# Performance work log

Measured on AMD Instinct MI355X. Metric: run time of the kernel, lower is better.

The kernel has to match this reference:

```python
"""Two layers of a hybrid parallel-branch backbone for a diffusion / flow-matching generator.

Inputs:
  x      (BATCH, SEQ, D_MODEL)      noisy latent tokens on a flattened grid of width GRID_W
  c      (BATCH, D_MODEL)           per-sample conditioning vector (timestep + pooled condition)
  ctx    (BATCH, CTX_LEN, D_MODEL)  context tokens, an un-noised prefix sharing the trunk weights
  c_ctx  (D_MODEL,)                 learned constant modulation vector for context tokens
  per-layer parameters stacked on a leading DEPTH axis.
Output:
  (BATCH, SEQ, D_MODEL) latent stream after DEPTH layers.

Each layer: adaLN(RMSNorm(.)) -> ONE combined input projection whose columns are split among
  A: differential attention (4 heads, QK-norm, 2-D axial rotary on latent tokens)
  B: FNet-style 2-D Fourier mixing per channel group (+ per-group linear map)
  C: gMLP spatial gating unit over 128-token chunks (bidirectional, per head group)
each branch times SiLU(gate path), projected to D_MODEL, merged by per-channel sigmoid gates
computed from the input, then ONE output projection and an adaLN-gated residual.
"""
import math
import jax, jax.numpy as jnp
from jax import lax

D_MODEL = 1024
BATCH = 2
SEQ = 8192
DEPTH = 2

CTX_LEN = 256
GRID_W = 64

A_HEADS = 4
A_QK_DIM = 64
A_V_DIM = 2 * A_QK_DIM
A_WIDTH = A_HEADS * A_V_DIM
B_GROUPS = 4
B_GROUP_DIM = 64
B_WIDTH = B_GROUPS * B_GROUP_DIM
C_GROUPS = 4
C_GROUP_DIM = 64
C_WIDTH = C_GROUPS * C_GROUP_DIM
CHUNK = 128

N_BRANCH = 3
Q_BLOCK = 128
ROPE_BASE = 10000.0
AXIS_DIM = A_QK_DIM // 2
EPS = 1e-6

OFF_Q = 0
OFF_K = OFF_Q + A_WIDTH
OFF_V = OFF_K + A_WIDTH
OFF_F = OFF_V + A_WIDTH
OFF_U = OFF_F + B_WIDTH
OFF_VC = OFF_U + C_WIDTH
OFF_GATE = OFF_VC + C_WIDTH
GATE_WIDTH = A_WIDTH + B_WIDTH + C_WIDTH
OFF_MERGE = OFF_GATE + GATE_WIDTH
IN_WIDTH = OFF_MERGE + N_BRANCH * D_MODEL


def rms_norm(x, g):
    xf = x.astype(jnp.float32)
    y = xf * lax.rsqrt(jnp.mean(xf * xf, axis=-1, keepdims=True) + EPS)
    return (y * g.astype(jnp.float32)).astype(x.dtype)


def axial_rope_tables(n_tok):
    n_rows = n_tok // GRID_W
    row = jnp.repeat(jnp.arange(n_rows), GRID_W).astype(jnp.float32)
    col = jnp.tile(jnp.arange(GRID_W), n_rows).astype(jnp.float32)
    freqs = ROPE_BASE ** (-jnp.arange(0, AXIS_DIM, 2, dtype=jnp.float32) / AXIS_DIM)
    ang_r = row[:, None] * freqs
    ang_c = col[:, None] * freqs
    ang = jnp.concatenate([ang_r, ang_r, ang_c, ang_c], axis=-1)
    return jnp.cos(ang), jnp.sin(ang)


def rotate_half_axial(x):
    xs = x.reshape(x.shape[:-1] + (2, 2, AXIS_DIM // 2))
    x1, x2 = xs[..., 0, :], xs[..., 1, :]
    return jnp.stack([-x2, x1], axis=-2).reshape(x.shape)


def apply_rope(t, cos, sin):
    cos = cos[None, :, None, None, :].astype(t.dtype)
    sin = sin[None, :, None, None, :].astype(t.dtype)
    return t * cos + rotate_half_axial(t) * sin


def diff_attend(q, k, v, lam):
    s = jnp.einsum('bqhcd,bkhcd->bhcqk', q, k).astype(jnp.float32) * (A_QK_DIM ** -0.5)
    a = jax.nn.softmax(s, axis=-1)
    w = a[:, :, 0] - lam * a[:, :, 1]
    return jnp.einsum('bhqk,bkhe->bqhe', w.astype(v.dtype), v)


def blocked_latent_attention(q, k, v, lam):
    b, n = q.shape[:2]
    qb = q.reshape(b, n // Q_BLOCK, Q_BLOCK, A_HEADS, 2, A_QK_DIM).swapaxes(0, 1)
    ob = lax.map(lambda blk: diff_attend(blk, k, v, lam), qb)
    return ob.swapaxes(0, 1).reshape(b, n, A_HEADS, A_V_DIM)


def fourier_mix(f, w_f, b_f):
    b, n, _ = f.shape
    fg = f.reshape(b, n, B_GROUPS, B_GROUP_DIM).astype(jnp.float32)
    fr = jnp.fft.fft2(fg, axes=(1, 3), norm="ortho").real.astype(f.dtype)
    y = jnp.einsum('bngc,gcd->bngd', fr, w_f) + b_f
    return y.reshape(b, n, B_WIDTH)


def chunk_sgu(u, vc, ln_g, ln_b, w_s, b_s):
    b, n, _ = vc.shape
    vf = vc.astype(jnp.float32)
    mu = jnp.mean(vf, axis=-1, keepdims=True)
    var = jnp.mean(jnp.square(vf - mu), axis=-1, keepdims=True)
    vn = ((vf - mu) * lax.rsqrt(var + EPS) * ln_g.astype(jnp.float32)
          + ln_b.astype(jnp.float32)).astype(vc.dtype)
    vn = vn.reshape(b, n // CHUNK, CHUNK, C_GROUPS, C_GROUP_DIM)
    s = jnp.einsum('gpq,bnqgc->bnpgc', w_s, vn) + b_s.T[:, :, None]
    return u * s.reshape(b, n, C_WIDTH)


def merge_branches(p, o_a, w_f, b_f, ln_g, ln_b, w_s, b_s, w_br_a, w_br_b, w_br_c, w_out):
    o_b = fourier_mix(p[..., OFF_F:OFF_U], w_f, b_f)
    o_c = chunk_sgu(p[..., OFF_U:OFF_VC], p[..., OFF_VC:OFF_GATE], ln_g, ln_b, w_s, b_s)
    gate = jax.nn.silu(p[..., OFF_GATE:OFF_MERGE])
    ya = (o_a * gate[..., :A_WIDTH]) @ w_br_a
    yb = (o_b * gate[..., A_WIDTH:A_WIDTH + B_WIDTH]) @ w_br_b
    yc = (o_c * gate[..., A_WIDTH + B_WIDTH:]) @ w_br_c
    m = jax.nn.sigmoid(p[..., OFF_MERGE:])
    y = (m[..., :D_MODEL] * ya + m[..., D_MODEL:2 * D_MODEL] * yb
         + m[..., 2 * D_MODEL:] * yc)
    return y @ w_out


def setup_inputs(seed: int = 0) -> dict:
    key = jax.random.key(seed)
    ks = jax.random.split(key, 28)
    L, D = DEPTH, D_MODEL

    def nrm(k, shape, scale):
        return jax.random.normal(k, shape, jnp.float32) * scale

    return {
        "x": nrm(ks[0], (BATCH, SEQ, D), 1.0),
        "c": nrm(ks[1], (BATCH, D), 1.0),
        "ctx": nrm(ks[2], (BATCH, CTX_LEN, D), 1.0),
        "c_ctx": nrm(ks[3], (D,), 1.0),
        "w_ada": nrm(ks[4], (L, D, 3 * D), 0.5 * D ** -0.5),
        "b_ada": nrm(ks[5], (L, 3 * D), 0.02),
        "g_norm": 1.0 + nrm(ks[6], (L, D), 0.02),
        "w_in": nrm(ks[7], (L, D, IN_WIDTH), D ** -0.5),
        "g_q": 1.0 + nrm(ks[8], (L, A_QK_DIM), 0.02),
        "g_k": 1.0 + nrm(ks[9], (L, A_QK_DIM), 0.02),
        "lam_q1": nrm(ks[10], (L, A_QK_DIM), 0.1),
        "lam_k1": nrm(ks[11], (L, A_QK_DIM), 0.1),
        "lam_q2": nrm(ks[12], (L, A_QK_DIM), 0.1),
        "lam_k2": nrm(ks[13], (L, A_QK_DIM), 0.1),
        "g_sub": 1.0 + nrm(ks[14], (L, A_V_DIM), 0.02),
        "w_f": nrm(ks[15], (L, B_GROUPS, B_GROUP_DIM, B_GROUP_DIM), B_GROUP_DIM ** -0.5),
        "b_f": nrm(ks[16], (L, B_GROUPS, B_GROUP_DIM), 0.02),
        "ln_g": 1.0 + nrm(ks[17], (L, C_WIDTH), 0.02),
        "ln_b": nrm(ks[18], (L, C_WIDTH), 0.02),
        "w_s": nrm(ks[19], (L, C_GROUPS, CHUNK, CHUNK), CHUNK ** -0.5),
        "b_s": 1.0 + nrm(ks[20], (L, C_GROUPS, CHUNK), 0.02),
        "w_br_a": nrm(ks[21], (L, A_WIDTH, D), A_WIDTH ** -0.5),
        "w_br_b": nrm(ks[22], (L, B_WIDTH, D), B_WIDTH ** -0.5),
        "w_br_c": nrm(ks[23], (L, C_WIDTH, D), C_WIDTH ** -0.5),
        "w_out": nrm(ks[24], (L, D, D), D ** -0.5),
    }


def reference(x, c, ctx, c_ctx, w_ada, b_ada, g_norm, w_in, g_q, g_k,
              lam_q1, lam_k1, lam_q2, lam_k2, g_sub, w_f, b_f, ln_g, ln_b,
              w_s, b_s, w_br_a, w_br_b, w_br_c, w_out):
    b, n, _ = x.shape
    n_ctx = ctx.shape[1]
    cos, sin = axial_rope_tables(n)
    for l in range(DEPTH):
        last = l == DEPTH - 1
        lam_init = 0.8 - 0.6 * math.exp(-0.3 * l)
        lam = (jnp.exp(jnp.sum(lam_q1[l].astype(jnp.float32) * lam_k1[l].astype(jnp.float32)))
               - jnp.exp(jnp.sum(lam_q2[l].astype(jnp.float32) * lam_k2[l].astype(jnp.float32)))
               + lam_init)

        shift, scale, gate = jnp.split(jax.nn.silu(c) @ w_ada[l] + b_ada[l], 3, axis=-1)
        shift_c, scale_c, gate_c = jnp.split(jax.nn.silu(c_ctx) @ w_ada[l] + b_ada[l], 3, axis=-1)
        h = rms_norm(x, g_norm[l]) * (1.0 + scale[:, None, :]) + shift[:, None, :]
        h_ctx = rms_norm(ctx, g_norm[l]) * (1.0 + scale_c) + shift_c

        if last:
            kv_ctx = h_ctx @ w_in[l][:, OFF_K:OFF_F]
        else:
            p_ctx = h_ctx @ w_in[l]
            kv_ctx = p_ctx[..., OFF_K:OFF_F]
        k_ctx = rms_norm(kv_ctx[..., :A_WIDTH].reshape(b, n_ctx, A_HEADS, 2, A_QK_DIM), g_k[l])
        v_ctx = kv_ctx[..., A_WIDTH:].reshape(b, n_ctx, A_HEADS, A_V_DIM)

        p = h @ w_in[l]
        q = apply_rope(rms_norm(p[..., OFF_Q:OFF_K].reshape(b, n, A_HEADS, 2, A_QK_DIM), g_q[l]), cos, sin)
        k = apply_rope(rms_norm(p[..., OFF_K:OFF_V].reshape(b, n, A_HEADS, 2, A_QK_DIM), g_k[l]), cos, sin)
        v = p[..., OFF_V:OFF_F].reshape(b, n, A_HEADS, A_V_DIM)
        k_all = jnp.concatenate([k, k_ctx], axis=1)
        v_all = jnp.concatenate([v, v_ctx], axis=1)
        o_a = blocked_latent_attention(q, k_all, v_all, lam)
        o_a = (rms_norm(o_a, g_sub[l]) * (1.0 - lam_init)).reshape(b, n, A_WIDTH)
        out = merge_branches(p, o_a, w_f[l], b_f[l], ln_g[l], ln_b[l], w_s[l], b_s[l],
                             w_br_a[l], w_br_b[l], w_br_c[l], w_out[l])

        if not last:
            q_c = rms_norm(p_ctx[..., OFF_Q:OFF_K].reshape(b, n_ctx, A_HEADS, 2, A_QK_DIM), g_q[l])
            o_ac = diff_attend(q_c, k_ctx, v_ctx, lam)
            o_ac = (rms_norm(o_ac, g_sub[l]) * (1.0 - lam_init)).reshape(b, n_ctx, A_WIDTH)
            out_c = merge_branches(p_ctx, o_ac, w_f[l], b_f[l], ln_g[l], ln_b[l], w_s[l], b_s[l],
                                   w_br_a[l], w_br_b[l], w_br_c[l], w_out[l])
            ctx = ctx + gate_c * out_c

        x = x + gate[:, None, :] * out
    return x
```

## Files before the change

### kernel.hip

```cpp
#include <hip/hip_runtime.h>
#include <cstdio>
#include <cstdint>

#ifndef MK_N_LAUNCHES
#define MK_N_LAUNCHES 1
#endif

#define LAS __attribute__((address_space(3)))
#define GAS __attribute__((address_space(1)))
typedef unsigned short bf16_t;
typedef short bf16x8 __attribute__((ext_vector_type(8)));
typedef short s16x4 __attribute__((ext_vector_type(4)));
typedef float f32x4 __attribute__((ext_vector_type(4)));
typedef float f32x2 __attribute__((ext_vector_type(2)));
typedef float f32x16 __attribute__((ext_vector_type(16)));
typedef unsigned u32x4 __attribute__((ext_vector_type(4)));
typedef unsigned u32x2 __attribute__((ext_vector_type(2)));

constexpr int DM = 1024, BATCH = 2, SEQ = 8192, NCTX = 256, DEPTH = 2;
constexpr int MLAT = BATCH * SEQ, MCTX = BATCH * NCTX, MT = MLAT + MCTX;
constexpr int NKEY = SEQ + NCTX, NKT = NKEY / 64;
constexpr int INW = 6400;
constexpr int OFF_Q = 0, OFF_K = 512, OFF_V = 1024, OFF_F = 1536, OFF_U = 1792, OFF_VC = 2048, OFF_GATE = 2304, OFF_MERGE = 3328;
constexpr int NPHYS = 6656;
constexpr float EPS = 1e-6f;
constexpr float QSCALE = 0.125f * 1.4426950408889634f;

constexpr size_t KiB = 1024, MiB = 1u << 20;
constexpr size_t WS_CTL = 0, CTL_ZERO_BYTES = 64 * KiB;
constexpr size_t WS_MODP = 1 * MiB;
constexpr size_t WS_MODF = WS_MODP + 2304 * KiB;
constexpr size_t WS_ROPE = WS_MODF + 72 * KiB;
constexpr size_t WS_TW = WS_ROPE + 16 * KiB;
constexpr size_t WS_LAM = WS_TW + 64 * KiB;
constexpr size_t WS_C128 = WS_LAM + 1 * KiB;
constexpr size_t WS_S128 = WS_C128 + 32 * KiB;
constexpr size_t WS_T64 = WS_S128 + 32 * KiB;
constexpr size_t WS_TC256 = WS_T64 + 16 * KiB;
constexpr size_t WS_WSIMG = WS_TC256 + 256 * KiB;
constexpr size_t WS_SMALL_END = WS_WSIMG + 256 * KiB;
static_assert(WS_SMALL_END <= 5 * MiB, "small tables");
constexpr size_t WS_WIN = 5 * MiB;
constexpr size_t WS_WBR = 31 * MiB;
constexpr size_t WS_WOUT = 35 * MiB;
constexpr size_t WS_CTX1 = 39 * MiB;
constexpr size_t WS_H = 41 * MiB;
constexpr size_t WS_A = 74 * MiB;
constexpr size_t WS_R = 107 * MiB;
constexpr size_t SZ_QG = (size_t)MT * 512 * 2, SZ_KIMG = (size_t)BATCH * 4 * NKT * 16384, SZ_Z2 = (size_t)MT * 512 * 2, SZ_UG = (size_t)MT * 256 * 2, SZ_GS = (size_t)MT * 768 * 2;
constexpr size_t WS_QG = WS_R, WS_KIMG = WS_QG + SZ_QG, WS_VIMG = WS_KIMG + SZ_KIMG, WS_Z2 = WS_VIMG + SZ_KIMG, WS_UG = WS_Z2 + SZ_Z2, WS_VC = WS_UG + SZ_UG, WS_GS = WS_VC + SZ_UG;
constexpr size_t WS_MS = WS_R;
constexpr size_t WS_END = WS_GS + SZ_GS;
constexpr size_t WS_MSC = 224 * MiB;
static_assert(WS_MS + (size_t)MT * 3072 <= WS_Z2 && WS_END <= WS_MSC && WS_MSC + (size_t)MCTX * 3072 * 2 <= 256 * MiB, "d_ws map");

__device__ __forceinline__ unsigned f2bf(float f) { unsigned u = __builtin_bit_cast(unsigned, f); return (u + 0x7fffu + ((u >> 16) & 1u)) >> 16; }
__device__ __forceinline__ unsigned pk2(float lo, float hi) { return f2bf(lo) | (f2bf(hi) << 16); }
__device__ __forceinline__ unsigned cvt_pk_bf16(float lo, float hi) { unsigned r; asm volatile("v_cvt_pk_bf16_f32 %0, %1, %2" : "=v"(r) : "v"(lo), "v"(hi)); return r; }
__device__ __forceinline__ float bf2f(unsigned short v) { return __builtin_bit_cast(float, (unsigned)v << 16); }
__device__ __forceinline__ float bflo(unsigned w) { return __builtin_bit_cast(float, w << 16); }
__device__ __forceinline__ float bfhi(unsigned w) { return __builtin_bit_cast(float, w & 0xffff0000u); }
__device__ __forceinline__ float fast_sigmoid(float x) { return __builtin_amdgcn_rcpf(1.0f + __builtin_amdgcn_exp2f(-1.4426950408889634f * x)); }
__device__ __forceinline__ unsigned ms_quant_pk(float x, unsigned sel, unsigned old) { const float q = __builtin_amdgcn_rcpf((1.0f / 255.0f) + __builtin_amdgcn_exp2f(__builtin_fmaf(x, -1.4426950408889634f, -7.994353436858858f)));
    return __builtin_amdgcn_cvt_pk_u8_f32(__builtin_fmaxf(q, 1.0f), sel, old); }
__device__ __forceinline__ float ub(unsigned w, int i) { return (float)((w >> (8 * i)) & 0xffu); }
__device__ __forceinline__ float fast_silu(float x) { return x * fast_sigmoid(x); }
__device__ __forceinline__ int crow(int r, int hi) { return (r & 3) + 8 * (r >> 2) + 4 * hi; }
__host__ __device__ __forceinline__ int perm32(int rho) { const int n = rho >> 4, i = rho & 15; return 8 * (i >> 2) + 4 * n + (i & 3); }
__host__ __device__ __forceinline__ int invperm32(int c) { return 16 * ((c >> 2) & 1) + 4 * (c >> 3) + (c & 3); }
#define LDS_WAIT() asm volatile("s_waitcnt lgkmcnt(0)" ::: "memory")
#define VM_WAIT() asm volatile("s_waitcnt vmcnt(0)" ::: "memory")

namespace pg8 {
constexpr int BM = 256, BK = 64, HALF = 128, HTB = HALF * BK * 2  , STAGE_BYTES = 8 * HTB;
__host__ __device__ __forceinline__ int lds_byte(int r, int c) { const int st = (r >> 4) * 2 + (c >> 5), rr = r & 15, cc = c & 31, ob = rr * 64 + cc * 2; return st * 1024 + (ob ^ (((ob >> 9) & 1) << 5)); }
__host__ __device__ __forceinline__ void stage_rc(int b, int& R, int& C) { const int st = b / 1024, sb = b % 1024, swz = sb ^ (((sb >> 9) & 1) << 5); R = (st >> 1) * 16 + swz / 64; C = (st & 1) * 32 + (swz % 64) / 2; }

struct Unit { int pm, pn, seg; };
struct Gemm { const bf16_t* A; const bf16_t* Bt; int lda, ldb; int k0_0, k0_1, k0_2; int nt_0, nt_1, nt_2; };

template <class Epi, class Sched, bool ALIGN_EPI = false, bool SP2 = false>
__device__ __forceinline__ void gemm_phase(LAS unsigned char* lds, const Gemm g, const Sched& S, const Epi& E, const int tid) {
    const int wid = __builtin_amdgcn_readfirstlane(tid >> 6), lane = tid & 63, wr = wid >> 2, wc = wid & 3, fr = lane & 15, fq = lane >> 4;
    unsigned voffA[2], voffB[2];
#pragma unroll
    for (int i = 0; i < 2; ++i) { int R, C; stage_rc(tid * 16 + i * 8192, R, C); voffA[i] = (unsigned)(R * g.lda + C) * 2u; voffB[i] = (unsigned)(R * g.ldb + C) * 2u; }
    const size_t kstep = (size_t)(BK * 2);
    const size_t hstepA = (size_t)HALF * g.lda * 2, hstepB = (size_t)HALF * g.ldb * 2;
    const size_t tstepA = 2 * hstepA, tstepB = 2 * hstepB;
    const unsigned ldsw = (unsigned)wid * 1024u;
    const int aoff = lds_byte(wr * 64 + fr, fq * 8), boff = lds_byte(wc * 32 + fr, fq * 8);
#define PG8_SA(b, h) (((b) * 2 + (h)) * HTB)
#define PG8_SB(b, h) ((4 + (b) * 2 + (h)) * HTB)
#define PG8_STAGE(bufoff, gbase, voff) do { _Pragma("unroll") for (int _i = 0; _i < 2; ++_i) \
        __builtin_amdgcn_global_load_lds((const unsigned*)((const char*)(gbase) + (voff)[_i]), (LAS unsigned*)(lds + (bufoff) + ldsw + _i * 8192), 16, 0, 0); } while (0)
#define PG8_LDA(dst, b, h) do { _Pragma("unroll") for (int m = 0; m < 4; ++m) _Pragma("unroll") for (int k = 0; k < 2; ++k) dst[m][k] = *(const LAS bf16x8*)(lds + PG8_SA(b, h) + aoff + m * 2048 + k * 1024); } while (0)
#define PG8_LDB(dst, b, h) do { _Pragma("unroll") for (int n = 0; n < 2; ++n) _Pragma("unroll") for (int k = 0; k < 2; ++k) dst[n][k] = *(const LAS bf16x8*)(lds + PG8_SB(b, h) + boff + n * 2048 + k * 1024); } while (0)
#define PG8_MMA(ai, bj, At, Bt) do { __builtin_amdgcn_s_setprio(1); _Pragma("unroll") for (int m = 0; m < 4; ++m) _Pragma("unroll") for (int n = 0; n < 2; ++n) _Pragma("unroll") for (int k = 0; k < 2; ++k) \
        acc[ai][bj][m][n] = __builtin_amdgcn_mfma_f32_16x16x32_bf16(Bt[n][k], At[m][k], acc[ai][bj][m][n], 0, 0, 0); __builtin_amdgcn_s_setprio(0); } while (0)
#define PG8_WAIT_V(n) asm volatile("s_waitcnt vmcnt(" #n ")" ::: "memory")
#define PG8_WAIT_L(n) asm volatile("s_waitcnt lgkmcnt(" #n ")" ::: "memory")
#define PG8_BAR __builtin_amdgcn_s_barrier()
#define PG8_SCHED __builtin_amdgcn_sched_barrier(0)
#define PG8_K0(u) ((u).seg == 0 ? g.k0_0 : ((u).seg == 1 ? g.k0_1 : g.k0_2))
#define PG8_NT(u) ((u).seg == 0 ? g.nt_0 : ((u).seg == 1 ? g.nt_1 : g.nt_2))
#define PG8_UA(u) ((const char*)g.A + (size_t)(u).pm * tstepA + (size_t)PG8_K0(u) * 2)
#define PG8_UB(u) ((const char*)g.Bt + (size_t)(u).pn * tstepB + (size_t)PG8_K0(u) * 2)
    Unit cur, nxt; int ui = 0;
// ... 177 lines not shown
__device__ __forceinline__ void transpose_item(const float* W, int ldw, int k0, int lcol0, bool perm, bf16_t* dst, int ldd, int prow0, int dcol0, LAS float* scr, int lane) {
#pragma unroll 8
    for (int i = 0; i < 32; ++i) { const int kk = 2 * i + (lane >> 5); scr[kk * 33 + (lane & 31)] = W[(size_t)(k0 + kk) * ldw + lcol0 + (lane & 31)]; }
    LDS_WAIT(); asm volatile("" ::: "memory");
    const int c = lane & 7;
#pragma unroll
    for (int j = 0; j < 4; ++j) { const int n = (lane >> 3) + 8 * j; const int jn = perm ? perm32(n) : n; const LAS float* s = scr + (8 * c) * 33 + jn;
        u32x4 o; o.x = pk2(s[0 * 33], s[1 * 33]); o.y = pk2(s[2 * 33], s[3 * 33]); o.z = pk2(s[4 * 33], s[5 * 33]); o.w = pk2(s[6 * 33], s[7 * 33]);
        *(GAS u32x4*)(dst + (size_t)(prow0 + n) * ldd + dcol0 + k0 + 8 * c) = o; }
    LDS_WAIT(); asm volatile("" ::: "memory");
}
__device__ __forceinline__ bool win_block_map(int pb, int& lcol, bool& perm) {
    const int tile = pb >> 3, w = pb & 7, bj = w >> 2, wc = w & 3;
    if (tile < 2) { lcol = OFF_Q + (4 * (tile & 1) + wc) * 64 + 32 * bj; perm = false; return true; }
    if (tile < 4) { lcol = OFF_K + (4 * (tile & 1) + wc) * 64 + 32 * bj; perm = false; return true; }
    perm = true;
    if (tile < 6) { lcol = OFF_V + 256 * (tile - 4) + 32 * w; return true; }
    if (tile < 8) return false;
    if (tile < 10) { lcol = (bj == 0 ? OFF_U : OFF_GATE + 768) + 128 * (tile - 8) + 32 * wc; return true; }
    if (tile == 10) { lcol = OFF_VC + 32 * w; return true; }
    if (tile < 14) { lcol = OFF_GATE + 256 * (tile - 11) + 32 * w; return true; }
    lcol = OFF_MERGE + 256 * (tile - 14) + 32 * w; return true;
}
__device__ __forceinline__ float cos2pi(int a, int n) { return cospif(2.0f * (float)a / (float)n); }
__device__ __forceinline__ float sin2pi(int a, int n) { return sinpif(2.0f * (float)a / (float)n); }

__device__ __forceinline__ void ph0_prologue(const Args& a, LAS unsigned char* lds, int tid, int lane, int wave, int vcu, int pmask) {
    unsigned char* ws = a.ws;
    const int gw = vcu * NWAVES + wave, NGW = GRID * NWAVES;
    const int gt = vcu * NTHREADS + tid, NGT = GRID * NTHREADS;
    if (pmask & 1) {
        LAS float* scr = (LAS float*)(lds + wave * 16384);
        constexpr int I_WIN_N = DEPTH * 208 * 16;
        constexpr int I_BR_N = DEPTH * 32 * 16;
        constexpr int I_OUT_N = DEPTH * 32 * 16;
        for (int it = gw; it < I_WIN_N + I_BR_N + I_OUT_N; it += NGW) {
            int r = it;
            if (r < I_WIN_N) {
                const int l = r / (208 * 16), q = r % (208 * 16), pb = q >> 4, kb = q & 15; int lcol; bool perm;
                if (!win_block_map(pb, lcol, perm)) continue;
                transpose_item(a.in[I_WIN] + (size_t)l * DM * INW, INW, 64 * kb, lcol, perm, (bf16_t*)(ws + WS_WIN) + (size_t)l * NPHYS * DM, DM, 32 * pb, 0, scr, lane);
                continue;
            }
            r -= I_WIN_N;
            if (r < I_BR_N) {
                const int l = r / 512, q = r % 512, pb = q >> 4, kb = q & 15;
                const float* W; int ksrc;
                if (kb < 8) { W = a.in[I_WBRA] + (size_t)l * 512 * DM; ksrc = 64 * kb; } else if (kb < 12) { W = a.in[I_WBRB] + (size_t)l * 256 * DM; ksrc = 64 * (kb - 8); } else { W = a.in[I_WBRC] + (size_t)l * 256 * DM; ksrc = 64 * (kb - 12); }
                transpose_item(W, DM, ksrc, 32 * pb, true, (bf16_t*)(ws + WS_WBR) + (size_t)l * DM * DM, DM, 32 * pb, 64 * kb - ksrc, scr, lane);
                continue;
            }
            r -= I_BR_N;
            { const int l = r / 512, q = r % 512, pb = q >> 4, kb = q & 15;
              transpose_item(a.in[I_WOUT] + (size_t)l * DM * DM, DM, 64 * kb, 32 * pb, false, (bf16_t*)(ws + WS_WOUT) + (size_t)l * DM * DM, DM, 32 * pb, 0, scr, lane); }
        }
    }
    __syncthreads();
    if (pmask & 2) {
        LAS float* Wb = (LAS float*)lds;
        LAS float* TR = Wb + 64 * 65;
        LAS float* Tt = TR + 64 * 128;
        LAS float* Wf = Tt + 64 * 132;
        for (int it = vcu; it < DEPTH * 4 * 16; it += GRID) {
            const int l = it / 64, g = (it >> 4) & 3, kb = it & 15;
            const float* win = a.in[I_WIN] + (size_t)l * DM * INW; const float* wf = a.in[I_WF] + (size_t)(l * 4 + g) * 64 * 64;
            for (int e = tid; e < 4096; e += NTHREADS) { const int r = e >> 6, c = e & 63; Wb[r * 65 + c] = win[(size_t)(64 * kb + r) * INW + OFF_F + 64 * g + c]; Wf[e] = wf[e]; }
            for (int e = tid; e < 64 * 128; e += NTHREADS) { const int c = e >> 7, ri = (e >> 6) & 1, cp = e & 63; const int ph = (c * cp) & 63; TR[e] = ri ? -sin2pi(ph, 64) : cos2pi(ph, 64); }
            __syncthreads();
            const int tk = tid >> 5, tn = tid & 31;
            { f32x4 acc[4];
#pragma unroll
              for (int i = 0; i < 4; ++i) acc[i] = (f32x4){0.f, 0.f, 0.f, 0.f};
#pragma unroll 4
              for (int c = 0; c < 64; ++c) { const f32x4 bv = *(const LAS f32x4*)(TR + c * 128 + 4 * tn);
#pragma unroll
                  for (int i = 0; i < 4; ++i) acc[i] += bv * Wb[(4 * tk + i) * 65 + c]; }
#pragma unroll
              for (int i = 0; i < 4; ++i) *(LAS f32x4*)(Tt + (4 * tk + i) * 132 + 4 * tn) = acc[i]; }
            __syncthreads();
            { const int ri = tn >> 4, td = tn & 15;
              f32x4 acc[4];
#pragma unroll
              for (int i = 0; i < 4; ++i) acc[i] = (f32x4){0.f, 0.f, 0.f, 0.f};
#pragma unroll 4
              for (int cp = 0; cp < 64; ++cp) { const f32x4 bv = *(const LAS f32x4*)(Wf + cp * 64 + 4 * td);
#pragma unroll
                  for (int i = 0; i < 4; ++i) acc[i] += bv * Tt[(4 * tk + i) * 132 + ri * 64 + cp]; }
              bf16_t* dst = (bf16_t*)(ws + WS_WIN) + (size_t)l * NPHYS * DM;
#pragma unroll
              for (int e = 0; e < 4; ++e) { const int ch = 64 * g + 4 * td + e, prow = 6 * 256 + ri * 256 + (ch & ~31) + invperm32(ch & 31);
                  u32x2 w; w.x = pk2(acc[0][e], acc[1][e]); w.y = pk2(acc[2][e], acc[3][e]);
                  *(u32x2*)(dst + (size_t)prow * DM + 64 * kb + 4 * tk) = w; } }
            __syncthreads();
        }
    }
    if (pmask & 4) {
        float* ropec = (float*)(ws + WS_ROPE); float* ropes = ropec + 2048;
        for (int e = gt; e < 2048; e += NGT) { const int pos = e >> 4, f = e & 15; const float freq = powf(10000.0f, -(float)(2 * f) / 32.0f); const float ang = (float)pos * freq; ropec[e] = cosf(ang); ropes[e] = sinf(ang); }
        f32x2* tw = (f32x2*)(ws + WS_TW);
        for (int e = gt; e < 8192; e += NGT) tw[e] = (f32x2){cos2pi(e, 8192), sin2pi(e, 8192)};
        bf16_t* c128 = (bf16_t*)(ws + WS_C128); bf16_t* s128 = (bf16_t*)(ws + WS_S128);
        for (int e = gt; e < 4 * 8 * 64 * 8; e += NGT) { const int j = e & 7, ln = (e >> 3) & 63, s = (e >> 9) & 7, mb = e >> 12; const int row = 32 * mb + (ln & 31), k = 16 * s + 8 * (j >> 2) + 4 * (ln >> 5) + (j & 3);
            const int ph = (row * k) & 127; c128[e] = (bf16_t)f2bf(cos2pi(ph, 128)); s128[e] = (bf16_t)f2bf(sin2pi(ph, 128)); }
        bf16_t* t64 = (bf16_t*)(ws + WS_T64);
        for (int e = gt; e < 2 * 8 * 64 * 8; e += NGT) { const int j = e & 7, ln = (e >> 3) & 63, s = (e >> 9) & 7, mb = e >> 12; const int row = 32 * mb + (ln & 31), k = 16 * s + 8 * (j >> 2) + 4 * (ln >> 5) + (j & 3);
            const int ri = k >> 6, c = k & 63, ph = (row * c) & 63; t64[e] = (bf16_t)f2bf(ri ? sin2pi(ph, 64) : cos2pi(ph, 64)); }
        bf16_t* tc256 = (bf16_t*)(ws + WS_TC256);
// ... 4 lines not shown
            wsimg[e] = (bf16_t)f2bf(a.in[I_WS][(size_t)lg * 128 * 128 + row * 128 + k]); }
        if (gt < DEPTH) { const int l = gt; float s1 = 0.f, s2 = 0.f;
            for (int i = 0; i < 64; ++i) { s1 += a.in[I_LQ1][l * 64 + i] * a.in[I_LK1][l * 64 + i]; s2 += a.in[I_LQ2][l * 64 + i] * a.in[I_LK2][l * 64 + i]; }
            const float lam_init = 0.8f - 0.6f * expf(-0.3f * (float)l);
            float* lam = (float*)(ws + WS_LAM); lam[2 * l] = expf(s1) - expf(s2) + lam_init; lam[2 * l + 1] = 1.0f - lam_init; }
    }
    if (pmask & 8) {
        float* part = (float*)(ws + WS_MODP);
        for (int it = gw; it < DEPTH * 12 * 32; it += NGW) {
            const int l = it / 384, q = it % 384, cc = q >> 5, kc = q & 31; const int col = 256 * cc + 4 * lane;
            const float* w = a.in[I_WADA] + (size_t)l * DM * 3072 + col;
            f32x4 s0 = {0.f, 0.f, 0.f, 0.f}, s1 = s0, s2 = s0;
#pragma unroll 8
            for (int kk = 0; kk < 32; ++kk) { const int k = 32 * kc + kk; const f32x4 wv = *(const f32x4*)(w + (size_t)k * 3072);
                const float a0 = fast_silu(a.in[I_C][k]), a1 = fast_silu(a.in[I_C][DM + k]), a2 = fast_silu(a.in[I_CCTX][k]);
                s0 += wv * a0; s1 += wv * a1; s2 += wv * a2; }
            float* p = part + ((size_t)(l * 32 + kc) * 3) * 3072 + col;
            *(f32x4*)(p) = s0; *(f32x4*)(p + 3072) = s1; *(f32x4*)(p + 2 * 3072) = s2;
        }
    }
}

__device__ __forceinline__ void prepass(const Args& a, int l, LAS unsigned char* lds, int tid, int lane, int wave, int vcu) {
    unsigned char* ws = a.ws;
    const float* part = (const float*)(ws + WS_MODP); float* modf = (float*)(ws + WS_MODF);
    if (l == 0) {
        if (tid < 72) { const int o = vcu * 72 + tid; const int ll = o / 9216, rj = o % 9216, r = rj / 3072, j = rj % 3072; float s = a.in[I_BADA][ll * 3072 + j];
#pragma unroll 4
            for (int kc = 0; kc < 32; ++kc) s += part[((size_t)(ll * 32 + kc) * 3 + r) * 3072 + j];
            modf[o] = s; }
    }
    const int row0 = vcu * 66, row1 = row0 + 66;
    LAS float* coef = (LAS float*)lds;
    for (int r = 0; r < 3; ++r) {
        const int lo = r == 0 ? 0 : (r == 1 ? SEQ : MLAT), hi = r == 0 ? SEQ : (r == 1 ? MLAT : MT);
        if (row1 <= lo || row0 >= hi) continue;
        for (int k = tid; k < DM; k += NTHREADS) {
            float sh, sc;
            if (l == 0) { sh = a.in[I_BADA][k]; sc = a.in[I_BADA][DM + k];
#pragma unroll 4
                for (int kc = 0; kc < 32; ++kc) { const float* p = part + ((size_t)(kc) * 3 + r) * 3072; sh += p[k]; sc += p[DM + k]; } }
            else { sh = modf[(size_t)(l * 3 + r) * 3072 + k]; sc = modf[(size_t)(l * 3 + r) * 3072 + DM + k]; }
            coef[(r * 2) * DM + k] = a.in[I_GNORM][l * DM + k] * (1.0f + sc); coef[(r * 2 + 1) * DM + k] = sh;
        }
    }
    __syncthreads();
    const float* xlat = l == 0 ? a.in[I_X] : a.out; const float* xctx = l == 0 ? a.in[I_CTX] : (const float*)(ws + WS_CTX1);
    bf16_t* H = (bf16_t*)(ws + WS_H);
    for (int m = row0 + wave; m < row1; m += NWAVES) {
        const int r = m < SEQ ? 0 : (m < MLAT ? 1 : 2);
        const float* xrow = m < MLAT ? xlat + (size_t)m * DM : xctx + (size_t)(m - MLAT) * DM;
        const GAS f32x4* xr = (const GAS f32x4*)xrow + lane;
        f32x4 v[4]; float s2 = 0.f;
#pragma unroll
        for (int j = 0; j < 4; ++j) { v[j] = xr[64 * j]; s2 += (v[j].x * v[j].x + v[j].y * v[j].y) + (v[j].z * v[j].z + v[j].w * v[j].w); }
#pragma unroll
        for (int o = 1; o < 64; o <<= 1) s2 += __shfl_xor(s2, o);
        const float rstd = rsqrtf(s2 * (1.0f / DM) + EPS);
        GAS u32x2* o8 = (GAS u32x2*)(H + (size_t)m * DM) + lane;
#pragma unroll
        for (int j = 0; j < 4; ++j) { const f32x4 ga = *(const LAS f32x4*)(coef + (r * 2) * DM + 256 * j + 4 * lane), sh = *(const LAS f32x4*)(coef + (r * 2 + 1) * DM + 256 * j + 4 * lane);
            const f32x4 h = v[j] * rstd * ga + sh; u32x2 w; w.x = pk2(h.x, h.y); w.y = pk2(h.z, h.w); o8[64 * j] = w; }
    }
    __syncthreads();
}

struct TileSched {
    int x, c, pn0, npn, nseg, nctx, cpn0, cnpn;
    __device__ __forceinline__ bool next(int i, pg8::Unit& u) const {
        const int ti = i / nseg; u.seg = i - ti * nseg;
        const int j = ti * 32 + c;
        if (j < 8 * npn) { u.pm = 8 * x + (j & 7); u.pn = pn0 + (j >> 3); return true; }
        const int id = (j - 8 * npn) * 8 + x;
        if (id < nctx) { u.pm = 64 + (id & 1); u.pn = cpn0 + (id >> 1); return true; }
        return false;
    }
};

struct EpiIn {
    unsigned char* ws; const float* gq; const float* gk; const float* ropec; const float* ropes;
    __device__ __forceinline__ bool operator()(f32x4 (&acc)[2][2][4][2], const pg8::Unit& u, int wr, int wc, int fr, int fq) const {
        const bool ctx = u.pm >= 64; const int b = ctx ? u.pm - 64 : (u.pm >> 5);
        const int rbase = u.pm * 256 + wr * 64 + fr;
        const int pn = u.pn;
        if (pn < 4) {
            const bool isK = pn >= 2; const int gi = 4 * (pn & 1) + wc, h = gi >> 1, comp = gi & 1;
            const float* gsrc = isK ? gk : gq;
            f32x4 gv[2][2];
#pragma unroll
            for (int bj = 0; bj < 2; ++bj)
#pragma unroll
                for (int n = 0; n < 2; ++n) gv[bj][n] = *(const f32x4*)(gsrc + 32 * bj + 16 * n + 4 * fq);
#pragma unroll
            for (int ai = 0; ai < 2; ++ai)
#pragma unroll
                for (int m = 0; m < 4; ++m) {
                    const int row = rbase + ai * 128 + m * 16;
                    f32x4 v[2][2]; float ss = 0.f;
#pragma unroll
                    for (int bj = 0; bj < 2; ++bj)
#pragma unroll
                        for (int n = 0; n < 2; ++n) { v[bj][n] = acc[ai][bj][m][n]; ss += (v[bj][n].x * v[bj][n].x + v[bj][n].y * v[bj][n].y) + (v[bj][n].z * v[bj][n].z + v[bj][n].w * v[bj][n].w); }
                    ss += __shfl_xor(ss, 16); ss += __shfl_xor(ss, 32);
                    const float rstd = rsqrtf(ss * (1.0f / 64.0f) + EPS);
#pragma unroll
                    for (int bj = 0; bj < 2; ++bj)
#pragma unroll
                        for (int n = 0; n < 2; ++n) v[bj][n] = v[bj][n] * rstd * gv[bj][n];
// ... 35 lines not shown
                    unsigned char* dst;
                    if (pn < 6) { const int kx = ctx ? SEQ + (row - MLAT - b * NCTX) : row - b * SEQ; const int h = 2 * (pn - 4) + bj;
                        dst = ws + WS_VIMG + ((size_t)((b * 4 + h) * NKT + (kx >> 6)) * 16 + wc * 4 + ((kx & 63) >> 4)) * 1024 + (kx & 15) * 64 + fq * 16; }
                    else if (pn < 8) dst = ws + WS_Z2 + ((size_t)row * 512 + 256 * (pn - 6) + lc) * 2;
                    else if (pn == 10) dst = ws + WS_VC + ((size_t)row * 256 + lc) * 2;
                    else if (pn < 14) {
#pragma unroll
                        for (int e = 0; e < 4; ++e) { p0[e] = fast_silu(p0[e]); p1[e] = fast_silu(p1[e]); }
                        dst = ws + WS_GS + ((size_t)row * 768 + 256 * (pn - 11) + lc) * 2; }
                    else {
                        unsigned q0 = 0u, q1 = 0u;
#pragma unroll
                        for (int e = 0; e < 4; ++e) { q0 = ms_quant_pk(p0[e], e, q0); q1 = ms_quant_pk(p1[e], e, q1); }
                        unsigned char* d8 = ctx ? ws + WS_MSC + ((size_t)(row - MLAT) * 3072 + 256 * (pn - 14) + lc) : ws + WS_MS + ((size_t)row * 3072 + 256 * (pn - 14) + lc);
                        u32x2 w8; w8.x = q0; w8.y = q1; *(u32x2*)d8 = w8; continue; }
                    u32x4 w; w.x = cvt_pk_bf16(p0.x, p0.y); w.y = cvt_pk_bf16(p0.z, p0.w); w.z = cvt_pk_bf16(p1.x, p1.y); w.w = cvt_pk_bf16(p1.z, p1.w);
                    *(u32x4*)dst = w;
                }
            }
        return true;
    }
};

struct EpiY {
    const unsigned char* MS; bf16_t* Y;
    __device__ __forceinline__ bool operator()(f32x4 (&acc)[2][2][4][2], const pg8::Unit& u, int wr, int wc, int fr, int fq) const {
        const int rbase = u.pm * 256 + wr * 64 + fr; const int seg = u.seg;
#pragma unroll
        for (int ai = 0; ai < 2; ++ai)
#pragma unroll
            for (int m = 0; m < 4; ++m) {
                const int row = rbase + ai * 128 + m * 16;
#pragma unroll
                for (int bj = 0; bj < 2; ++bj) {
                    const int col = 256 * u.pn + 128 * bj + 32 * wc + 8 * fq;
                    const unsigned char* mp = MS + (size_t)row * 3072 + seg * 1024 + col;
                    const u32x2 mn = *(const u32x2*)mp;
                    f32x4& p0 = acc[ai][bj][m][0]; f32x4& p1 = acc[ai][bj][m][1];
                    if (seg < 2) { const u32x2 md = *(const u32x2*)(mp + 1024);
#pragma unroll
                        for (int e = 0; e < 4; ++e) { p0[e] *= ub(mn.x, e) * __builtin_amdgcn_rcpf(ub(md.x, e)); p1[e] *= ub(mn.y, e) * __builtin_amdgcn_rcpf(ub(md.y, e)); } }
                    else {
#pragma unroll
                        for (int e = 0; e < 4; ++e) { p0[e] *= ub(mn.x, e) * (1.0f / 255.0f); p1[e] *= ub(mn.y, e) * (1.0f / 255.0f); }
                        u32x4 w; w.x = cvt_pk_bf16(p0[0], p0[1]); w.y = cvt_pk_bf16(p0[2], p0[3]); w.z = cvt_pk_bf16(p1[0], p1[1]); w.w = cvt_pk_bf16(p1[2], p1[3]);
                        *(u32x4*)(Y + (size_t)row * DM + col) = w; }
                }
            }
        return seg == 2;
    }
};

struct EpiOut {
    const float* xlat; float* olat; const float* xctx; float* octx; const float* gate;
    __device__ __forceinline__ bool operator()(f32x4 (&acc)[2][2][4][2], const pg8::Unit& u, int wr, int wc, int fr, int fq) const {
        const bool ctx = u.pm >= 64; const int r = ctx ? 2 : (u.pm >> 5);
        const int rbase = u.pm * 256 + wr * 64 + fr;
        const float* src = ctx ? xctx - (size_t)MLAT * DM : xlat; float* dst = ctx ? octx - (size_t)MLAT * DM : olat;
#pragma unroll
        for (int bj = 0; bj < 2; ++bj)
#pragma unroll
            for (int n = 0; n < 2; ++n) {
                const int col = 256 * u.pn + 128 * bj + 32 * wc + 16 * n + 4 * fq;
                const f32x4 gv = *(const f32x4*)(gate + (size_t)r * 3072 + col);
#pragma unroll
                for (int ai = 0; ai < 2; ++ai)
#pragma unroll
                    for (int m = 0; m < 4; ++m) { const size_t off = (size_t)(rbase + ai * 128 + m * 16) * DM + col;
                        const f32x4 xo = *(const f32x4*)(src + off); *(f32x4*)(dst + off) = xo + gv * acc[ai][bj][m][n]; }
            }
        return true;
    }
};


__device__ __forceinline__ f32x4 mini_block(const bf16_t* A, int lda, const bf16_t* Bt, int ldb, int m0, int n0, int k0, int nk, int fr, int fq, f32x4 acc) {
    const bf16_t* ap = A + (size_t)(m0 + fr) * lda + k0 + 8 * fq; const bf16_t* bp = Bt + (size_t)(n0 + fr) * ldb + k0 + 8 * fq;
#pragma unroll 8
    for (int s = 0; s < nk; s += 32) acc = __builtin_amdgcn_mfma_f32_16x16x32_bf16(*(const bf16x8*)(bp + s), *(const bf16x8*)(ap + s), acc, 0, 0, 0);
    return acc;
}
__device__ __forceinline__ int mini_lcol(int n0, int fq) { return (n0 & ~31) + 8 * fq + 4 * ((n0 >> 4) & 1); }
__device__ __forceinline__ void ctx_merge_gates(unsigned char* ws, const bf16_t* Wl, int gw, int lane) {
    const int fr = lane & 15, fq = lane >> 4; const bf16_t* H = (const bf16_t*)(ws + WS_H); bf16_t* MS = (bf16_t*)(ws + WS_MS);
    for (int blk = gw; blk < 32 * 192; blk += GRID * NWAVES) { const int m0 = MLAT + 16 * (blk & 31), n0 = 16 * (blk >> 5);
        const f32x4 acc = mini_block(H, DM, Wl + (size_t)(14 * 256) * DM, DM, m0, n0, 0, DM, fr, fq, (f32x4){0.f, 0.f, 0.f, 0.f});
        u32x2 w; w.x = cvt_pk_bf16(fast_sigmoid(acc[0]), fast_sigmoid(acc[1])); w.y = cvt_pk_bf16(fast_sigmoid(acc[2]), fast_sigmoid(acc[3]));
        *(u32x2*)(MS + (size_t)(m0 + fr) * 3072 + mini_lcol(n0, fq)) = w; }
}
__device__ __forceinline__ void ctx_branch_proj(unsigned char* ws, const bf16_t* Wbr, int gw, int lane) {
    const int fr = lane & 15, fq = lane >> 4; const bf16_t* A = (const bf16_t*)(ws + WS_A); const unsigned char* MS = (const unsigned char*)(ws + WS_MSC) - (size_t)MLAT * 3072; bf16_t* Y = (bf16_t*)(ws + WS_H);
    for (int blk = gw; blk < 32 * 64; blk += GRID * NWAVES) { const int m0 = MLAT + 16 * (blk & 31), n0 = 16 * (blk >> 5); const int lc = mini_lcol(n0, fq);
        f32x4 y = {0.f, 0.f, 0.f, 0.f};
#pragma unroll
        for (int seg = 0; seg < 3; ++seg) { const int k0 = seg == 0 ? 0 : (seg == 1 ? 512 : 768), nk = seg == 0 ? 512 : 256;
            const f32x4 acc = mini_block(A, DM, Wbr, DM, m0, n0, k0, nk, fr, fq, (f32x4){0.f, 0.f, 0.f, 0.f});
            const unsigned mg = *(const unsigned*)(MS + (size_t)(m0 + fr) * 3072 + seg * 1024 + lc);
            y[0] += acc[0] * ub(mg, 0) * (1.0f / 255.0f); y[1] += acc[1] * ub(mg, 1) * (1.0f / 255.0f); y[2] += acc[2] * ub(mg, 2) * (1.0f / 255.0f); y[3] += acc[3] * ub(mg, 3) * (1.0f / 255.0f); }
        u32x2 w; w.x = cvt_pk_bf16(y[0], y[1]); w.y = cvt_pk_bf16(y[2], y[3]);
        *(u32x2*)(Y + (size_t)(m0 + fr) * DM + lc) = w; }
}
__device__ __forceinline__ void ctx_out_proj(unsigned char* ws, const bf16_t* Wout, const float* ctx_in, const float* gate_ctx, int gw, int lane) {
    const int fr = lane & 15, fq = lane >> 4; const bf16_t* Y = (const bf16_t*)(ws + WS_H); float* C1 = (float*)(ws + WS_CTX1);
    for (int blk = gw; blk < 32 * 64; blk += GRID * NWAVES) { const int m0 = MLAT + 16 * (blk & 31), n0 = 16 * (blk >> 5);
        const f32x4 acc = mini_block(Y, DM, Wout, DM, m0, n0, 0, DM, fr, fq, (f32x4){0.f, 0.f, 0.f, 0.f});
        const size_t off = (size_t)(m0 - MLAT + fr) * DM + n0 + 4 * fq;
        const f32x4 g = *(const f32x4*)(gate_ctx + n0 + 4 * fq), x = *(const f32x4*)(ctx_in + off);
        *(f32x4*)(C1 + off) = x + g * acc; }
}

typedef short v4i16_t __attribute__((ext_vector_type(4)));
__device__ __forceinline__ s16x4 vtr(LAS const unsigned char* p) { return __builtin_bit_cast(s16x4, __builtin_amdgcn_ds_read_tr16_b64_v4i16((LAS v4i16_t*)p)); }
__device__ __forceinline__ int tr_lane_off(int lane) { return ((lane >> 4) & 1) * 32 + (lane & 3) * 8 + (4 * (lane >> 5) + ((lane & 15) >> 2)) * 64; }
__device__ __forceinline__ bf16x8 bfrag(LAS const unsigned char* piece_plus_laneoff) {
    const s16x4 lo = vtr(piece_plus_laneoff), hi = vtr(piece_plus_laneoff + 512);
    return (bf16x8){lo[0], lo[1], lo[2], lo[3], hi[0], hi[1], hi[2], hi[3]};
}
template <class RP> __device__ __forceinline__ void stage_pieces(LAS unsigned char* dst, int nrows, int ncols, RP rp, int tid) {
    const int cpr = ncols >> 3, total = nrows * cpr, pcs = ncols >> 5;
    for (int c = tid; c < total; c += NTHREADS) { const int row = c / cpr, cc = c - row * cpr;
        const u32x4 v = *(const u32x4*)(rp(row) + cc * 8);
        *(LAS u32x4*)(dst + ((row >> 4) * pcs + (cc >> 2)) * 1024 + (row & 15) * 64 + (cc & 3) * 16) = v; }
}
#define MFMA32(a, b, c) __builtin_amdgcn_mfma_f32_32x32x16_bf16(a, b, c, 0, 0, 0)
__device__ __forceinline__ bf16x8 afrag_img(const bf16_t* img, int KS, int mb, int s, int lane) { return *(const bf16x8*)(img + ((size_t)(mb * KS + s) * 64 + lane) * 8); }

__device__ __forceinline__ void f1_unit(unsigned char* ws, LAS unsigned char* lds, int unit, int tid, int lane, int wave) {
    const int b = unit >> 7, c = (unit >> 1) & 63, chh = unit & 1;
    bf16_t* Z2 = (bf16_t*)(ws + WS_Z2);
    const bf16_t* base = Z2 + ((size_t)(b * SEQ + c)) * 512 + chh * 128;
    stage_pieces(lds, 128, 128, [&](int r) { return base + (size_t)r * 64 * 512; }, tid);
    stage_pieces(lds + 32768, 128, 128, [&](int r) { return base + (size_t)r * 64 * 512 + 256; }, tid);
    __syncthreads();
    const int mb = wave & 3, cbp = wave >> 2, hi = lane >> 5, r32 = lane & 31, lo = tr_lane_off(lane);
    const bf16_t* c128 = (const bf16_t*)(ws + WS_C128); const bf16_t* s128 = (const bf16_t*)(ws + WS_S128);
    f32x16 outr[2], t1[2], t2[2];
#pragma unroll
    for (int e = 0; e < 2; ++e) { outr[e] = f32x16{}; t1[e] = f32x16{}; t2[e] = f32x16{}; }
#pragma unroll 1
    for (int s = 0; s < 8; ++s) {
        const bf16x8 cf = afrag_img(c128, 8, mb, s, lane), sf = afrag_img(s128, 8, mb, s, lane);
#pragma unroll
        for (int e = 0; e < 2; ++e) {
            const bf16x8 xr = bfrag(lds + (s * 4 + 2 * cbp + e) * 1024 + lo), xi = bfrag(lds + 32768 + (s * 4 + 2 * cbp + e) * 1024 + lo);
            outr[e] = MFMA32(cf, xr, outr[e]); outr[e] = MFMA32(sf, xi, outr[e]); t1[e] = MFMA32(cf, xi, t1[e]); t2[e] = MFMA32(sf, xr, t2[e]);
        }
    }
    const f32x2* tw = (const f32x2*)(ws + WS_TW);
#pragma unroll
    for (int e = 0; e < 2; ++e)
#pragma unroll
        for (int r = 0; r < 16; ++r) {
            const int k1 = 32 * mb + crow(r, hi), ch = chh * 128 + 32 * (2 * cbp + e) + r32;
            const float yr = outr[e][r], yi = t1[e][r] - t2[e][r];
            const f32x2 t = tw[(c * k1) & 8191];
            bf16_t* o = Z2 + ((size_t)(b * SEQ + 64 * k1 + c)) * 512 + ch;
            o[0] = (bf16_t)f2bf(yr * t.x + yi * t.y); o[256] = (bf16_t)f2bf(yi * t.x - yr * t.y);
            if ((r & 3) == 3) __builtin_amdgcn_sched_barrier(0);
        }
    __syncthreads();
// ... 278 lines not shown
#endif
#ifndef PHMASK
#define PHMASK 0xffff
#endif
#define EN(b) (((PHMASK) >> (b)) & 1)
#define LAUNDER() int tid_ = tid, vcu_ = vcu; asm volatile("" : "+v"(tid_)); asm volatile("" : "+s"(vcu_)); const int lane_ = tid_ & 63, wave_ = __builtin_amdgcn_readfirstlane(tid_ >> 6); (void)lane_; (void)wave_
#pragma unroll 1
    for (int pc = args.ph_lo; pc < args.ph_hi; ++pc) {
        const int ph = (REPEAT_PHASE >= 0 && pc > REPEAT_PHASE) ? pc - 1 : pc;
        const int l = ph >= 7 ? 1 : 0;
        const bool second = (REPEAT_PHASE >= 0 && pc == REPEAT_PHASE + 1); (void)second;
        const int kind = ph == 0 ? 6 : ((ph == 1 || ph == 7) ? 7 : (ph < 7 ? ph - 2 : ph - 8));
        const bf16_t* Wl = (const bf16_t*)(ws + WS_WIN) + (size_t)l * NPHYS * DM;
        LAUNDER();
        if (kind == 6) { if (EN(0)) ph0_prologue(args, lds, tid_, lane_, wave_, vcu_, second ? PRO_PROBE : 15); }
        else if (kind == 7) { if (EN(1)) prepass(args, ph == 1 ? 0 : 1, lds, tid_, lane_, wave_, vcu_); }
        else if (kind == 0) { if (EN(2)) {
            pg8::Gemm g{(const bf16_t*)(ws + WS_H), Wl, DM, DM, 0, 0, 0, 16, 16, 16};
            TileSched S{vcu_ >> 5, vcu_ & 31, 0, 14, 1, l == 0 ? 52 : 8, l == 0 ? 0 : 2, l == 0 ? 26 : 4};
            EpiIn E{ws, args.in[I_GQ] + l * 64, args.in[I_GK] + l * 64, (const float*)(ws + WS_ROPE), (const float*)(ws + WS_ROPE) + 2048};
            pg8::gemm_phase<EpiIn, TileSched, true, true>(lds, g, S, E, tid_); } }
        else if (kind == 1) { if (EN(4)) {
            if (!second) {
                if (EN(8)) f1_unit(ws, lds, vcu_, tid_, lane_, wave_);
                const int nsgu = l == 0 ? 132 : 128;
                if (EN(9)) for (int cu = 255 - vcu_; cu < nsgu; cu += GRID) sgu_unit(args, l, lds, cu, tid_, lane_, wave_);
                if (EN(10) && l == 0 && vcu_ < 8) ctxf_unit(args, l, lds, vcu_, tid_, lane_, wave_);
            }
            const int bh = vcu_ >> 5, qb = vcu_ & 31;
            if (EN(12)) {
                const int nun = (l == 0 && qb < 2) ? 3 : 2;
#pragma unroll 1
                for (int ui = 0; ui < nun; ++ui) {
                    const int qrow0 = ui < 2 ? (bh >> 2) * SEQ + 256 * qb + 128 * ui : MLAT + (bh >> 2) * NCTX + 128 * qb;
                    attn_unit(args, l, lds, bh >> 2, bh & 3, qrow0, ui < 2 ? 0 : SEQ / 64, ui < 2 ? NKT : NCTX / 64, tid_, lane_, wave_, second);
                }
            } } }
        else if (kind == 2) { if (EN(5)) {
            if (EN(11)) f2_unit(args, l, lds, vcu_, tid_, lane_, wave_);
            pg8::Gemm g{(const bf16_t*)(ws + WS_H), Wl, DM, DM, 0, 0, 0, 16, 16, 16};
            TileSched S{vcu_ >> 5, vcu_ & 31, 14, 12, 1, 0, 14, 12};
            EpiIn E{ws, nullptr, nullptr, nullptr, nullptr};
            pg8::gemm_phase<EpiIn, TileSched, true, true>(lds, g, S, E, tid_); } }
        else if (kind == 3) { if (EN(6)) {
            pg8::Gemm g{(const bf16_t*)(ws + WS_A), (const bf16_t*)(ws + WS_WBR) + (size_t)l * DM * DM, DM, DM, 0, 512, 768, 8, 4, 4};
            TileSched S{vcu_ >> 5, vcu_ & 31, 0, 4, 3, 0, 0, 4};
            if (l == 0) ctx_branch_proj(ws, (const bf16_t*)(ws + WS_WBR), vcu_ * NWAVES + wave_, lane_);
            EpiY E{(const unsigned char*)(ws + WS_MS), (bf16_t*)(ws + WS_H)};
            pg8::gemm_phase<EpiY, TileSched, true, true>(lds, g, S, E, tid_); } }
        else { if (EN(7)) {
            pg8::Gemm g{(const bf16_t*)(ws + WS_H), (const bf16_t*)(ws + WS_WOUT) + (size_t)l * DM * DM, DM, DM, 0, 0, 0, 16, 16, 16};
            TileSched S{vcu_ >> 5, vcu_ & 31, 0, 4, 1, 0, 0, 4};
            if (l == 0) ctx_out_proj(ws, (const bf16_t*)(ws + WS_WOUT), args.in[I_CTX], (const float*)(ws + WS_MODF) + 2 * 3072 + 2048, vcu_ * NWAVES + wave_, lane_);
            EpiOut E{l == 0 ? args.in[I_X] : args.out, args.out, args.in[I_CTX], (float*)(ws + WS_CTX1), (const float*)(ws + WS_MODF) + (size_t)(l * 3) * 3072 + 2048};
            pg8::gemm_phase<EpiOut, TileSched, true, true>(lds, g, S, E, tid_); } }
        if (pc + 1 < args.ph_hi) { XcdBarrier b2_ = bar; asm volatile("" : "+s"(b2_.bar)); xcd_barrier(b2_); }
    }
}

extern "C" void kernel_launch(void* const* d_in, const int* in_sizes, int n_in, void* d_out, int out_size, void* d_ws, size_t ws_size, hipStream_t stream) {
    static int ready = 0;
    if (ready == 0) {
        if (n_in != 25 || out_size != MLAT * DM || ws_size < 256 * MiB) { fprintf(stderr, "kernel_launch: unexpected shapes (n_in %d out %d ws %zu)\n", n_in, out_size, ws_size); ready = -1; return; }
        int dev = 0, cus = 0, per_cu = 0;
        hipGetDevice(&dev); hipDeviceGetAttribute(&cus, hipDeviceAttributeMultiprocessorCount, dev);
        if (hipFuncSetAttribute((const void*)fwd_kernel, hipFuncAttributeMaxDynamicSharedMemorySize, LDS_BYTES) != hipSuccess) { fprintf(stderr, "kernel_launch: hipFuncSetAttribute failed\n"); ready = -1; return; }
        hipOccupancyMaxActiveBlocksPerMultiprocessor(&per_cu, (const void*)fwd_kernel, NTHREADS, LDS_BYTES);
        (void)hipGetLastError();
        if (cus != GRID || per_cu < 1) fprintf(stderr, "kernel_launch: note: %d CUs, occupancy %d blocks/CU (built for 256 CUs, 1 block/CU)\n", cus, per_cu);
        ready = (cus >= GRID) ? 1 : -1;
    }
    if (ready < 0) return;
    hipMemsetAsync((char*)d_ws + WS_CTL, 0, CTL_ZERO_BYTES, stream);
    Args a{};
    for (int i = 0; i < 25; ++i) a.in[i] = (const float*)d_in[i];
    a.out = (float*)d_out; a.ws = (unsigned char*)d_ws;
#if MK_N_LAUNCHES == 1
    a.ph_lo = 0; a.ph_hi = N_PHASES;
    hipLaunchKernelGGL(fwd_kernel, dim3(GRID), dim3(NTHREADS), LDS_BYTES, stream, a);
#else
    for (int p = 0; p < N_PHASES; ++p) { a.ph_lo = p; a.ph_hi = p + 1; hipLaunchKernelGGL(fwd_kernel, dim3(GRID), dim3(NTHREADS), LDS_BYTES, stream, a); }
#endif
}
```

Measured before the change: 1.743 ms.

## Store layer-0 residual stream as bf16 in workspace and reread it in layer 1

```diff
diff --git a/kernel.hip b/kernel.hip
--- a/kernel.hip
+++ b/kernel.hip
@@ -51,9 +51,13 @@
 constexpr size_t WS_QG = WS_R, WS_KIMG = WS_QG + SZ_QG, WS_VIMG = WS_KIMG + SZ_KIMG, WS_Z2 = WS_VIMG + SZ_KIMG, WS_UG = WS_Z2 + SZ_Z2, WS_VC = WS_UG + SZ_UG, WS_GS = WS_VC + SZ_UG;
 constexpr size_t WS_MS = WS_R;
 constexpr size_t WS_END = WS_GS + SZ_GS;
+constexpr size_t WS_X1B0 = 229 * MiB, WS_X1B1 = 215 * MiB;
+constexpr int X1B_SPLIT = 13824;
 constexpr size_t WS_MSC = 224 * MiB;
+static_assert(WS_X1B1 >= WS_END && WS_X1B1 + (size_t)(MLAT - X1B_SPLIT) * 2048 <= WS_MSC && WS_MSC + (size_t)MCTX * 3072 <= WS_X1B0 && WS_X1B0 + (size_t)X1B_SPLIT * 2048 <= 256 * MiB, "x1b map");
 static_assert(WS_MS + (size_t)MT * 3072 <= WS_Z2 && WS_END <= WS_MSC && WS_MSC + (size_t)MCTX * 3072 * 2 <= 256 * MiB, "d_ws map");
 
+__host__ __device__ __forceinline__ size_t x1b_off(int row) { return row < X1B_SPLIT ? WS_X1B0 + (size_t)row * 2048 : WS_X1B1 + (size_t)(row - X1B_SPLIT) * 2048; }
 __device__ __forceinline__ unsigned f2bf(float f) { unsigned u = __builtin_bit_cast(unsigned, f); return (u + 0x7fffu + ((u >> 16) & 1u)) >> 16; }
 __device__ __forceinline__ unsigned pk2(float lo, float hi) { return f2bf(lo) | (f2bf(hi) << 16); }
 __device__ __forceinline__ unsigned cvt_pk_bf16(float lo, float hi) { unsigned r; asm volatile("v_cvt_pk_bf16_f32 %0, %1, %2" : "=v"(r) : "v"(lo), "v"(hi)); return r; }
@@ -337,7 +341,7 @@
             }
             r -= I_BR_N;
             { const int l = r / 512, q = r % 512, pb = q >> 4, kb = q & 15;
-              transpose_item(a.in[I_WOUT] + (size_t)l * DM * DM, DM, 64 * kb, 32 * pb, false, (bf16_t*)(ws + WS_WOUT) + (size_t)l * DM * DM, DM, 32 * pb, 0, scr, lane); }
+              transpose_item(a.in[I_WOUT] + (size_t)l * DM * DM, DM, 64 * kb, 32 * pb, true, (bf16_t*)(ws + WS_WOUT) + (size_t)l * DM * DM, DM, 32 * pb, 0, scr, lane); }
         }
     }
     __syncthreads();
@@ -448,8 +452,16 @@
         const float* xrow = m < MLAT ? xlat + (size_t)m * DM : xctx + (size_t)(m - MLAT) * DM;
         const GAS f32x4* xr = (const GAS f32x4*)xrow + lane;
         f32x4 v[4]; float s2 = 0.f;
-#pragma unroll
-        for (int j = 0; j < 4; ++j) { v[j] = xr[64 * j]; s2 += (v[j].x * v[j].x + v[j].y * v[j].y) + (v[j].z * v[j].z + v[j].w * v[j].w); }
+        if (l == 1 && m < MLAT) {
+            const GAS u32x2* xb = (const GAS u32x2*)(ws + x1b_off(m)) + lane;
+#pragma unroll
+            for (int j = 0; j < 4; ++j) { const u32x2 t = xb[64 * j]; v[j] = (f32x4){bflo(t.x), bfhi(t.x), bflo(t.y), bfhi(t.y)}; }
+        } else {
+#pragma unroll
+            for (int j = 0; j < 4; ++j) v[j] = xr[64 * j];
+        }
+#pragma unroll
+        for (int j = 0; j < 4; ++j) s2 += (v[j].x * v[j].x + v[j].y * v[j].y) + (v[j].z * v[j].z + v[j].w * v[j].w);
 #pragma unroll
         for (int o = 1; o < 64; o <<= 1) s2 += __shfl_xor(s2, o);
         const float rstd = rsqrtf(s2 * (1.0f / DM) + EPS);
@@ -591,27 +603,35 @@
 };
 
 struct EpiOut {
-    const float* xlat; float* olat; const float* xctx; float* octx; const float* gate;
+    const float* xin; float* out; unsigned char* ws; const float* gate; int layer;
     __device__ __forceinline__ bool operator()(f32x4 (&acc)[2][2][4][2], const pg8::Unit& u, int wr, int wc, int fr, int fq) const {
-        const bool ctx = u.pm >= 64; const int r = ctx ? 2 : (u.pm >> 5);
+        const int r = u.pm >> 5;
         const int rbase = u.pm * 256 + wr * 64 + fr;
-        const float* src = ctx ? xctx - (size_t)MLAT * DM : xlat; float* dst = ctx ? octx - (size_t)MLAT * DM : olat;
-#pragma unroll
-        for (int bj = 0; bj < 2; ++bj)
-#pragma unroll
-            for (int n = 0; n < 2; ++n) {
-                const int col = 256 * u.pn + 128 * bj + 32 * wc + 16 * n + 4 * fq;
-                const f32x4 gv = *(const f32x4*)(gate + (size_t)r * 3072 + col);
-#pragma unroll
-                for (int ai = 0; ai < 2; ++ai)
-#pragma unroll
-                    for (int m = 0; m < 4; ++m) { const size_t off = (size_t)(rbase + ai * 128 + m * 16) * DM + col;
-                        const f32x4 xo = *(const f32x4*)(src + off); *(f32x4*)(dst + off) = xo + gv * acc[ai][bj][m][n]; }
-            }
+        f32x4 xa[2][2], xb[2][2], xc[2][2];
+#define EO_C(g) (256 * u.pn + 128 * ((g) >> 2) + 32 * wc + 8 * fq)
+#define EO_ROW(g, mm) (rbase + (((g) >> 1) & 1) * 128 + (2 * ((g) & 1) + (mm)) * 16)
+#define EO_LOAD(dst, g) do { _Pragma("unroll") for (int mm = 0; mm < 2; ++mm) { \
+            if (layer == 0) { const float* p_ = xin + (size_t)EO_ROW(g, mm) * DM + EO_C(g); dst[mm][0] = *(const f32x4*)p_; dst[mm][1] = *(const f32x4*)(p_ + 4); } \
+            else { const u32x4 t_ = *(const u32x4*)(ws + x1b_off(EO_ROW(g, mm)) + (size_t)EO_C(g) * 2); dst[mm][0] = (f32x4){bflo(t_.x), bfhi(t_.x), bflo(t_.y), bfhi(t_.y)}; dst[mm][1] = (f32x4){bflo(t_.z), bfhi(t_.z), bflo(t_.w), bfhi(t_.w)}; } } } while (0)
+#define EO_STORE(srcv, g) do { const f32x4 g0_ = *(const f32x4*)(gate + (size_t)r * 3072 + EO_C(g)), g1_ = *(const f32x4*)(gate + (size_t)r * 3072 + EO_C(g) + 4); \
+            _Pragma("unroll") for (int mm = 0; mm < 2; ++mm) { \
+                const f32x4 y0_ = srcv[mm][0] + g0_ * acc[((g) >> 1) & 1][(g) >> 2][2 * ((g) & 1) + mm][0], y1_ = srcv[mm][1] + g1_ * acc[((g) >> 1) & 1][(g) >> 2][2 * ((g) & 1) + mm][1]; \
+                if (layer == 0) { u32x4 w_; w_.x = cvt_pk_bf16(y0_.x, y0_.y); w_.y = cvt_pk_bf16(y0_.z, y0_.w); w_.z = cvt_pk_bf16(y1_.x, y1_.y); w_.w = cvt_pk_bf16(y1_.z, y1_.w); *(u32x4*)(ws + x1b_off(EO_ROW(g, mm)) + (size_t)EO_C(g) * 2) = w_; } \
+                else { float* p_ = out + (size_t)EO_ROW(g, mm) * DM + EO_C(g); *(f32x4*)p_ = y0_; *(f32x4*)(p_ + 4) = y1_; } } } while (0)
+        EO_LOAD(xa, 0); EO_LOAD(xb, 1); EO_LOAD(xc, 2);
+        EO_STORE(xa, 0); EO_LOAD(xa, 3);
+        EO_STORE(xb, 1); EO_LOAD(xb, 4);
+        EO_STORE(xc, 2); EO_LOAD(xc, 5);
+        EO_STORE(xa, 3); EO_LOAD(xa, 6);
+        EO_STORE(xb, 4); EO_LOAD(xb, 7);
+        EO_STORE(xc, 5); EO_STORE(xa, 6); EO_STORE(xb, 7);
+#undef EO_C
+#undef EO_ROW
+#undef EO_LOAD
+#undef EO_STORE
         return true;
     }
 };
-
 
 __device__ __forceinline__ f32x4 mini_block(const bf16_t* A, int lda, const bf16_t* Bt, int ldb, int m0, int n0, int k0, int nk, int fr, int fq, f32x4 acc) {
     const bf16_t* ap = A + (size_t)(m0 + fr) * lda + k0 + 8 * fq; const bf16_t* bp = Bt + (size_t)(n0 + fr) * ldb + k0 + 8 * fq;
@@ -643,8 +663,8 @@
     const int fr = lane & 15, fq = lane >> 4; const bf16_t* Y = (const bf16_t*)(ws + WS_H); float* C1 = (float*)(ws + WS_CTX1);
     for (int blk = gw; blk < 32 * 64; blk += GRID * NWAVES) { const int m0 = MLAT + 16 * (blk & 31), n0 = 16 * (blk >> 5);
         const f32x4 acc = mini_block(Y, DM, Wout, DM, m0, n0, 0, DM, fr, fq, (f32x4){0.f, 0.f, 0.f, 0.f});
-        const size_t off = (size_t)(m0 - MLAT + fr) * DM + n0 + 4 * fq;
-        const f32x4 g = *(const f32x4*)(gate_ctx + n0 + 4 * fq), x = *(const f32x4*)(ctx_in + off);
+        const int col = mini_lcol(n0, fq); const size_t off = (size_t)(m0 - MLAT + fr) * DM + col;
+        const f32x4 g = *(const f32x4*)(gate_ctx + col), x = *(const f32x4*)(ctx_in + off);
         *(f32x4*)(C1 + off) = x + g * acc; }
 }
 
@@ -1029,7 +1049,7 @@
             pg8::Gemm g{(const bf16_t*)(ws + WS_H), (const bf16_t*)(ws + WS_WOUT) + (size_t)l * DM * DM, DM, DM, 0, 0, 0, 16, 16, 16};
             TileSched S{vcu_ >> 5, vcu_ & 31, 0, 4, 1, 0, 0, 4};
             if (l == 0) ctx_out_proj(ws, (const bf16_t*)(ws + WS_WOUT), args.in[I_CTX], (const float*)(ws + WS_MODF) + 2 * 3072 + 2048, vcu_ * NWAVES + wave_, lane_);
-            EpiOut E{l == 0 ? args.in[I_X] : args.out, args.out, args.in[I_CTX], (float*)(ws + WS_CTX1), (const float*)(ws + WS_MODF) + (size_t)(l * 3) * 3072 + 2048};
+            EpiOut E{args.in[I_X], args.out, ws, (const float*)(ws + WS_MODF) + (size_t)(l * 3) * 3072 + 2048, l};
             pg8::gemm_phase<EpiOut, TileSched, true, true>(lds, g, S, E, tid_); } }
         if (pc + 1 < args.ph_hi) { XcdBarrier b2_ = bar; asm volatile("" : "+s"(b2_.bar)); xcd_barrier(b2_); }
     }
```

Result: no change. 1.726 ms (-1.0%).
